# Kernel optimization log

Measured on AMD Instinct MI355X. Metric: run time of the kernel, lower is better.

The kernel has to match this reference:

```python
import math
import jax, jax.numpy as jnp
from jax import lax

D_MODEL = 2048
BATCH = 1
SEQ = 8192
DEPTH = 4
DEC_BATCH = 8
DEC_SEQ = 2048

N_EVEN = (DEPTH + 1) // 2
N_ODD = DEPTH // 2
EPS = 1e-6
D_FF = 5632
POOL_WIDTH = D_MODEL // 2
POOL_WINDOWS = (2, 4, 8, 16)
N_POOL_GROUPS = len(POOL_WINDOWS)
POOL_GROUP = POOL_WIDTH // N_POOL_GROUPS
HYENA_WIDTH = D_MODEL - POOL_WIDTH
HYENA_EMB_BANDS = 16
HYENA_EMB_DIM = 1 + 2 * HYENA_EMB_BANDS
HYENA_FILTER_ORDER = 64
HYENA_FAST_DECAY = 0.3
HYENA_SLOW_DECAY = 1.5
HYENA_TARGET = 1e-2
AB_IN = POOL_WIDTH + 3 * HYENA_WIDTH
N_HEADS = 16
N_KV_HEADS = 4
HEAD_DIM = 128
GQA_GROUP = N_HEADS // N_KV_HEADS
WINDOW = 128
BLOCK = 128
QKV_OUT = (N_HEADS + 2 * N_KV_HEADS) * HEAD_DIM
N_BUCKETS = 32
MAX_DISTANCE = 128


def rmsnorm(x, g):
    xf = x.astype(jnp.float32)
    y = xf * lax.rsqrt(jnp.mean(xf * xf, axis=-1, keepdims=True) + EPS)
    return (y * g.astype(jnp.float32)).astype(x.dtype)


def swiglu(h, w_in, w_out):
    gate, up = jnp.split(h @ w_in, 2, axis=-1)
    return (jax.nn.silu(gate) * up) @ w_out


def multiscale_pool(u, w_grp, scale):
    B, L, _ = u.shape
    uf = u.astype(jnp.float32)
    cs = jnp.concatenate([jnp.zeros((B, 1, POOL_WIDTH), jnp.float32), jnp.cumsum(uf, axis=1)], axis=1)
    t = jnp.arange(L)
    outs = []
    for g, w in enumerate(POOL_WINDOWS):
        sl = slice(g * POOL_GROUP, (g + 1) * POOL_GROUP)
        lo = jnp.clip(t - w // 2, 0, L)
        hi = jnp.clip(t + w // 2, 0, L)
        csg = cs[..., sl]
        s = jnp.take(csg, hi, axis=1) - jnp.take(csg, lo, axis=1)
        mean = s / (hi - lo).astype(jnp.float32)[None, :, None]
        outs.append(mean - uf[..., sl])
    p = jnp.stack(outs, axis=2).astype(u.dtype)
    y = jnp.einsum('blgc,gcd->blgd', p, w_grp).reshape(B, L, POOL_WIDTH)
    return y * scale


def hyena_filters(L, w1, b1, w2, b2, w3, b3, w4, b4, freq):
    f32 = jnp.float32
    t = jnp.linspace(0.0, 1.0, L, dtype=f32)[:, None]
    w = 2.0 * math.pi * jnp.arange(L, dtype=f32)[:, None] / L
    f = jnp.linspace(1e-4, HYENA_EMB_BANDS - 1, HYENA_EMB_BANDS, dtype=f32)[None, :]
    z = jnp.concatenate([t, jnp.cos(f * w), -jnp.sin(f * w)], axis=-1)
    fr = freq.astype(f32)
    h = jnp.sin(fr * (z @ w1.astype(f32) + b1.astype(f32)))
    h = jnp.sin(fr * (h @ w2.astype(f32) + b2.astype(f32)))
    h = jnp.sin(fr * (h @ w3.astype(f32) + b3.astype(f32)))
    h = h @ w4.astype(f32) + b4.astype(f32)
    min_decay = math.log(HYENA_TARGET) / HYENA_SLOW_DECAY
    max_decay = math.log(HYENA_TARGET) / HYENA_FAST_DECAY
    deltas = jnp.linspace(min_decay, max_decay, HYENA_WIDTH, dtype=f32)
    decay = jnp.exp(-t * jnp.abs(deltas)[None, :])
    h_f = h[:, :HYENA_WIDTH] * decay
    h_b = h[:, HYENA_WIDTH:] * decay
    k = jnp.concatenate([h_f, jnp.zeros((1, HYENA_WIDTH), f32), h_b[:0:-1]], axis=0)
    return k / jnp.sum(jnp.abs(k), axis=0, keepdims=True)


def hyena(u, conv_w, conv_b, w1, b1, w2, b2, w3, b3, w4, b4, freq, d_bias):
    B, L, _ = u.shape
    up = jnp.pad(u, ((0, 0), (1, 1), (0, 0)))
    uc = up[:, :-2] * conv_w[0] + up[:, 1:-1] * conv_w[1] + up[:, 2:] * conv_w[2] + conv_b
    x0, x1, v = jnp.split(uc, 3, axis=-1)
    k = hyena_filters(L, w1, b1, w2, b2, w3, b3, w4, b4, freq)
    v = (v * x1).astype(jnp.float32)
    vf = jnp.fft.rfft(v, n=2 * L, axis=1)
    kf = jnp.fft.rfft(k, axis=0)
    y = jnp.fft.irfft(vf * kf[None], n=2 * L, axis=1)[:, :L] + v * d_bias.astype(jnp.float32)
    return (y * x0.astype(jnp.float32)).astype(u.dtype)


def t5_buckets(rel):
    nb = N_BUCKETS // 2
    max_exact = nb // 2
    ret = (rel > 0).astype(jnp.int32) * nb
    n = jnp.abs(rel)
    large = max_exact + (jnp.log(jnp.maximum(n, 1).astype(jnp.float32) / max_exact)
                         / math.log(MAX_DISTANCE / max_exact) * (nb - max_exact)).astype(jnp.int32)
    large = jnp.minimum(large, nb - 1)
    return ret + jnp.where(n < max_exact, n, large)


def windowed_gqa(h, w_qkv, w_o, sink, rel_bias):
    B, L, _ = h.shape
    nb = L // BLOCK
    q, k, v = jnp.split(h @ w_qkv, [N_HEADS * HEAD_DIM, (N_HEADS + N_KV_HEADS) * HEAD_DIM], axis=-1)
    q = q.reshape(B, nb, BLOCK, N_KV_HEADS, GQA_GROUP, HEAD_DIM)

    def band(t):
        t = t.reshape(B, L, N_KV_HEADS, HEAD_DIM)
        t = jnp.pad(t, ((0, 0), (BLOCK, BLOCK), (0, 0), (0, 0))).reshape(B, nb + 2, BLOCK, N_KV_HEADS, HEAD_DIM)
        return jnp.concatenate([t[:, :-2], t[:, 1:-1], t[:, 2:]], axis=2)

    kb, vb = band(k), band(v)
    s = jnp.einsum('bnqkgd,bnpkd->bnkgqp', q, kb).astype(jnp.float32) / math.sqrt(HEAD_DIM)
    qi = jnp.arange(BLOCK)[:, None]
    pj = jnp.arange(3 * BLOCK)[None, :] - BLOCK
    rel = pj - qi
    bias = rel_bias.astype(jnp.float32)[t5_buckets(rel)]
    bias = bias.transpose(2, 0, 1).reshape(N_KV_HEADS, GQA_GROUP, BLOCK, 3 * BLOCK)
    kpos = jnp.arange(nb)[:, None] * BLOCK + pj
    valid = (jnp.abs(rel) <= WINDOW)[None] & ((kpos >= 0) & (kpos < L))[:, None, :]
    s = jnp.where(valid[None, :, None, None], s + bias, -jnp.inf)
    sink_l = sink.astype(jnp.float32).reshape(1, 1, N_KV_HEADS, GQA_GROUP, 1, 1)
    m = jnp.maximum(jnp.max(s, axis=-1, keepdims=True), sink_l)
    p = jnp.exp(s - m)
    p = p / (jnp.sum(p, axis=-1, keepdims=True) + jnp.exp(sink_l - m))
    o = jnp.einsum('bnkgqp,bnpkd->bnqkgd', p.astype(h.dtype), vb).reshape(B, L, N_HEADS * HEAD_DIM)
    return o @ w_o


def trunk(x, p):
    for layer in range(DEPTH):
        x = x + 0.5 * swiglu(rmsnorm(x, p['norm_ffn1'][layer]), p['ffn1_wi'][layer], p['ffn1_wo'][layer])
        h = rmsnorm(x, p['norm_mix'][layer])
        i = layer // 2
        if layer % 2 == 0:
            u = h @ p['ab_w_in'][i]
            ua, ub = u[..., :POOL_WIDTH], u[..., POOL_WIDTH:]
            ya = multiscale_pool(ua, p['pool_w'][i], p['pool_scale'][i])
            yb = hyena(ub, p['hy_conv_w'][i], p['hy_conv_b'][i],
                       p['hy_ff_w1'][i], p['hy_ff_b1'][i], p['hy_ff_w2'][i], p['hy_ff_b2'][i],
                       p['hy_ff_w3'][i], p['hy_ff_b3'][i], p['hy_ff_w4'][i], p['hy_ff_b4'][i],
                       p['hy_freq'][i], p['hy_d'][i])
            x = x + jnp.concatenate([ya, yb], axis=-1) @ p['ab_w_out'][i]
        else:
            x = x + windowed_gqa(h, p['attn_w_qkv'][i], p['attn_w_o'][i], p['attn_sink'][i], p['rel_bias'])
        x = x + 0.5 * swiglu(rmsnorm(x, p['norm_ffn2'][layer]), p['ffn2_wi'][layer], p['ffn2_wo'][layer])
    return rmsnorm(x, p['norm_final'])


def setup_inputs(seed: int = 0) -> dict:
    key = jax.random.key(seed)
    ks = jax.random.split(key, 32)
    f32 = jnp.float32

    def nrm(k, shape, scale):
        return jax.random.normal(k, shape, f32) * scale

    def gain(k, shape):
        return 1.0 + 0.05 * jax.random.normal(k, shape, f32)

    return {
        'x_prompt': nrm(ks[0], (BATCH, SEQ, D_MODEL), 1.0),
        'x_sample': nrm(ks[1], (DEC_BATCH, DEC_SEQ, D_MODEL), 1.0),
        'norm_ffn1': gain(ks[2], (DEPTH, D_MODEL)),
        'ffn1_wi': nrm(ks[3], (DEPTH, D_MODEL, 2 * D_FF), D_MODEL ** -0.5),
        'ffn1_wo': nrm(ks[4], (DEPTH, D_FF, D_MODEL), D_FF ** -0.5),
        'norm_mix': gain(ks[5], (DEPTH, D_MODEL)),
        'ab_w_in': nrm(ks[6], (N_EVEN, D_MODEL, AB_IN), D_MODEL ** -0.5),
        'pool_w': nrm(ks[7], (N_EVEN, N_POOL_GROUPS, POOL_GROUP, POOL_GROUP), POOL_GROUP ** -0.5),
        'pool_scale': 1.0 + 0.1 * jax.random.normal(ks[8], (N_EVEN, POOL_WIDTH), f32),
        'hy_conv_w': nrm(ks[9], (N_EVEN, 3, 3 * HYENA_WIDTH), 3 ** -0.5),
        'hy_conv_b': nrm(ks[10], (N_EVEN, 3 * HYENA_WIDTH), 0.02),
        'hy_ff_w1': nrm(ks[11], (N_EVEN, HYENA_EMB_DIM, HYENA_FILTER_ORDER), HYENA_EMB_DIM ** -0.5),
        'hy_ff_b1': nrm(ks[12], (N_EVEN, HYENA_FILTER_ORDER), 0.1),
        'hy_ff_w2': nrm(ks[13], (N_EVEN, HYENA_FILTER_ORDER, HYENA_FILTER_ORDER), HYENA_FILTER_ORDER ** -0.5),
        'hy_ff_b2': nrm(ks[14], (N_EVEN, HYENA_FILTER_ORDER), 0.1),
        'hy_ff_w3': nrm(ks[15], (N_EVEN, HYENA_FILTER_ORDER, HYENA_FILTER_ORDER), HYENA_FILTER_ORDER ** -0.5),
        'hy_ff_b3': nrm(ks[16], (N_EVEN, HYENA_FILTER_ORDER), 0.1),
        'hy_ff_w4': nrm(ks[17], (N_EVEN, HYENA_FILTER_ORDER, 2 * HYENA_WIDTH), HYENA_FILTER_ORDER ** -0.5),
        'hy_ff_b4': nrm(ks[18], (N_EVEN, 2 * HYENA_WIDTH), 0.1),
        'hy_freq': 1.0 + 0.1 * jax.random.normal(ks[19], (N_EVEN, HYENA_FILTER_ORDER), f32),
        'hy_d': nrm(ks[20], (N_EVEN, HYENA_WIDTH), 1.0),
        'ab_w_out': nrm(ks[21], (N_EVEN, D_MODEL, D_MODEL), D_MODEL ** -0.5),
        'attn_w_qkv': nrm(ks[22], (N_ODD, D_MODEL, QKV_OUT), D_MODEL ** -0.5),
        'attn_w_o': nrm(ks[23], (N_ODD, N_HEADS * HEAD_DIM, D_MODEL), (N_HEADS * HEAD_DIM) ** -0.5),
# ... rest of the reference not shown
```

## Files before the change

### kernel.hip

```cpp
#include <hip/hip_runtime.h>
#include <cstdio>
#include <cstdint>

#ifndef MK_PER_PHASE
#define MK_PER_PHASE 0
#endif

#define LAS __attribute__((address_space(3)))
#define GAS __attribute__((address_space(1)))
typedef unsigned short bf16;
typedef short bf16x8 __attribute__((ext_vector_type(8)));
typedef float f32x4 __attribute__((ext_vector_type(4)));
typedef float f32x2 __attribute__((ext_vector_type(2)));
typedef unsigned u32x4 __attribute__((ext_vector_type(4)));
typedef unsigned u32x2 __attribute__((ext_vector_type(2)));
typedef float f32x16 __attribute__((ext_vector_type(16)));

constexpr int D = 2048, DFF = 5632, T = 24576, TP = 8192, LS = 2048, NSEQ_S = 8;
constexpr int NH = 16, NKV = 4, HD = 128, QKV = 3072, ABIN = 4096, PW = 1024, HW = 1024;
constexpr float EPS = 1e-6f;
constexpr int NPHASES = 32;

constexpr size_t SZ_WI = (size_t)2 * DFF * D * 2, SZ_WO = (size_t)D * DFF * 2;
constexpr size_t SZ_FFN = SZ_WI + SZ_WO;
// ... 76 lines not shown
    __syncthreads();
    if (threadIdx.x == 0) {
        unsigned* bar = b.bar;
        __builtin_amdgcn_s_waitcnt(0);
        unsigned nloc = b.st[0], nx = b.st[1];
        if (nloc == 0u) { xcd_barrier_complete(bar, b.x, nloc, nx); b.st[0] = nloc; b.st[1] = nx; }
        const unsigned old = xb_add(&bar[XB_XSUB(b.x)], 1u);
        const unsigned gen = old / nloc;
        if (old + 1u == (gen + 1u) * nloc) {
            __builtin_amdgcn_fence(__ATOMIC_RELEASE, "agent");
            asm volatile("s_waitcnt vmcnt(0)" ::: "memory");
            const unsigned og = xb_add(&bar[XB_TOP], 1u);
            const unsigned tg = og / nx;
            if (og + 1u == (tg + 1u) * nx) xb_add(&bar[XB_TOPGEN], 1u);
            else XB_SPIN(xb_ld(&bar[XB_TOPGEN]) == tg, bar);
            __builtin_amdgcn_fence(__ATOMIC_ACQUIRE, "agent");
            xb_add(&bar[XB_XGEN(b.x)], 1u);
            asm volatile("s_waitcnt vmcnt(0)" ::: "memory");
        } else {
            XB_SPIN(xb_ld(&bar[XB_XGEN(b.x)]) == gen, bar);
            __builtin_amdgcn_fence(__ATOMIC_ACQUIRE, "agent");
            asm volatile("s_waitcnt vmcnt(0)" ::: "memory");
        }
    }
    __syncthreads();
}

namespace pg8 {
constexpr int BM = 256, BK = 64, HALF = 128, HTB = HALF * BK * 2, STAGE_BYTES = 8 * HTB, NXCD = 8, WGM = 8;
__host__ __device__ __forceinline__ int lds_byte(int r, int c) { const int st = (r >> 4) * 2 + (c >> 5), rr = r & 15, cc = c & 31, ob = rr * 64 + cc * 2; return st * 1024 + (ob ^ (((ob >> 9) & 1) << 5)); }
__host__ __device__ __forceinline__ void stage_rc(int b, int& R, int& C) { const int st = b / 1024, sb = b % 1024, swz = sb ^ (((sb >> 9) & 1) << 5); R = (st >> 1) * 16 + swz / 64; C = (st & 1) * 32 + (swz % 64) / 2; }
__host__ __device__ __forceinline__ int perm32(int rho) { const int n = rho >> 4, i = rho & 15; return 8 * (i >> 2) + 4 * n + (i & 3); }
struct Unit { int pm, pn; };
struct Gemm { const bf16* A; const bf16* Bt; int M, N, K, lda, ldb, acs; };
struct StaticOrder {
    int nM, nN, nwg, G, c, wgm, rev;
    __device__ void init(int M, int N, int G_, int c_, int rev_ = 0) { nM = M / BM; nN = N / BM; nwg = nM * nN; G = G_; c = c_; wgm = (nN == 8) ? 4 : WGM; rev = rev_; }
    __device__ bool next(int i, Unit& u) const {
        const long L = (long)i * G + c; if (L >= nwg) return false;
        int wgid = (int)L; { const int q = nwg / NXCD, r = nwg % NXCD, xcd = wgid % NXCD, off = wgid / NXCD; wgid = (xcd < r ? xcd * (q + 1) : r * (q + 1) + (xcd - r) * q) + off; }
        const int nig = wgm * nN, gid = wgid / nig, fm = gid * wgm, gsz = (nM - fm) < wgm ? (nM - fm) : wgm;
        u.pm = fm + ((wgid % nig) % gsz); u.pn = (wgid % nig) / gsz; if (rev) u.pm = nM - 1 - u.pm; return true;
    }
};
template <class Epi, bool ALIGN_EPI>
__device__ __forceinline__ void gemm_phase(LAS unsigned char* lds, const Gemm g, const StaticOrder& S, const Epi& E, const int tid) {
    const int wid = __builtin_amdgcn_readfirstlane(tid >> 6), lane = tid & 63, wr = wid >> 2, wc = wid & 3, fr = lane & 15, fq = lane >> 4;
    const int K = g.K, nt = K / BK;
    unsigned voffA[2], voffB[2];
#pragma unroll
    for (int i = 0; i < 2; ++i) { int R, C; stage_rc(tid * 16 + i * 8192, R, C); const int Rb = (R & ~31) + perm32(R & 31);
        voffA[i] = (unsigned)(R * g.lda + C) * 2u; voffB[i] = (unsigned)(Rb * g.ldb + C) * 2u; }
    const size_t kstep = (size_t)(BK * 2);
    const size_t hstepA = (size_t)HALF * g.lda * 2, hstepB = (size_t)HALF * g.ldb * 2;
    const size_t tstepA = 2 * hstepA, tstepB = 2 * hstepB;
    const unsigned ldsw = (unsigned)wid * 1024u;
    const int aoff = lds_byte(wr * 64 + fr, fq * 8), boff = lds_byte(wc * 32 + fr, fq * 8);
#define PG8_SA(b, h) (((b) * 2 + (h)) * HTB)
#define PG8_SB(b, h) ((4 + (b) * 2 + (h)) * HTB)
#define PG8_STAGE(bufoff, gbase, voff) do { _Pragma("unroll") for (int _i = 0; _i < 2; ++_i) \
        __builtin_amdgcn_global_load_lds((const unsigned*)((const char*)(gbase) + (voff)[_i]), (LAS unsigned*)(lds + (bufoff) + ldsw + _i * 8192), 16, 0, 0); } while (0)
#define PG8_LDA(dst, b, h) do { _Pragma("unroll") for (int m = 0; m < 4; ++m) _Pragma("unroll") for (int k = 0; k < 2; ++k) dst[m][k] = *(const LAS bf16x8*)(lds + PG8_SA(b, h) + aoff + m * 2048 + k * 1024); } while (0)
#define PG8_LDB(dst, b, h) do { _Pragma("unroll") for (int n = 0; n < 2; ++n) _Pragma("unroll") for (int k = 0; k < 2; ++k) dst[n][k] = *(const LAS bf16x8*)(lds + PG8_SB(b, h) + boff + n * 2048 + k * 1024); } while (0)
#define PG8_MMA(ai, bj, At, Bt) do { __builtin_amdgcn_s_setprio(1); _Pragma("unroll") for (int m = 0; m < 4; ++m) _Pragma("unroll") for (int n = 0; n < 2; ++n) _Pragma("unroll") for (int k = 0; k < 2; ++k) \
        acc[ai][bj][m][n] = __builtin_amdgcn_mfma_f32_16x16x32_bf16(Bt[n][k], At[m][k], acc[ai][bj][m][n], 0, 0, 0); __builtin_amdgcn_s_setprio(0); } while (0)
#define PG8_WAIT_V(n) asm volatile("s_waitcnt vmcnt(" #n ")" ::: "memory")
#define PG8_WAIT_L(n) asm volatile("s_waitcnt lgkmcnt(" #n ")" ::: "memory")
#define PG8_BAR __builtin_amdgcn_s_barrier()
#define PG8_SCHED __builtin_amdgcn_sched_barrier(0)
    Unit cur, nxt; int ui = 0; int rs_pm = -1;
    if (!S.next(0, cur)) return;
    f32x4 acc[2][2][4][2];
#pragma unroll
    for (int a = 0; a < 2; ++a)
#pragma unroll
        for (int b = 0; b < 2; ++b)
#pragma unroll
            for (int m = 0; m < 4; ++m)
#pragma unroll
                for (int n = 0; n < 2; ++n) acc[a][b][m][n] = (f32x4){0.f, 0.f, 0.f, 0.f};
    bf16x8 At[4][2], B0[2][2], B1[2][2];
    const char* cA = (const char*)g.A + (size_t)cur.pm * tstepA + (size_t)cur.pn * g.acs; const char* cB = (const char*)g.Bt + (size_t)cur.pn * tstepB;
    PG8_STAGE(PG8_SB(0, 0), cB, voffB); PG8_STAGE(PG8_SB(0, 1), cB + hstepB, voffB); PG8_STAGE(PG8_SA(0, 0), cA, voffA); PG8_STAGE(PG8_SA(0, 1), cA + hstepA, voffA);
    if (wr == 1) PG8_BAR;
    PG8_WAIT_V(2); PG8_BAR;
    PG8_STAGE(PG8_SB(1, 0), cB + kstep, voffB); PG8_STAGE(PG8_SA(1, 0), cA + kstep, voffA); PG8_STAGE(PG8_SB(1, 1), cB + hstepB + kstep, voffB);
    PG8_WAIT_V(6); PG8_BAR;
    for (;;) {
        const bool has_next = S.next(ui + 1, nxt);
        const char* nA = has_next ? (const char*)g.A + (size_t)nxt.pm * tstepA + (size_t)nxt.pn * g.acs : cA; const char* nB = has_next ? (const char*)g.Bt + (size_t)nxt.pn * tstepB : cB;
        for (int t = 0; t < nt; t += 2) {
            const bool last = (t == nt - 2);
            const char* a1 = cA + (size_t)(t + 1) * kstep;
            const char* a2 = last ? nA : cA + (size_t)(t + 2) * kstep; const char* b2 = last ? nB : cB + (size_t)(t + 2) * kstep;
            const char* a3 = a2 + kstep; const char* b3 = b2 + kstep;
            PG8_LDB(B0, 0, 0); PG8_LDB(B1, 0, 1); PG8_SCHED; PG8_LDA(At, 0, 0); PG8_STAGE(PG8_SA(1, 1), a1 + hstepA, voffA);
            PG8_WAIT_V(8); PG8_WAIT_L(0); PG8_BAR; PG8_MMA(0, 0, At, B0); PG8_MMA(0, 1, At, B1); PG8_BAR; PG8_SCHED;
            PG8_LDA(At, 0, 1); PG8_STAGE(PG8_SB(0, 0), b2, voffB); PG8_STAGE(PG8_SB(0, 1), b2 + hstepB, voffB); PG8_STAGE(PG8_SA(0, 0), a2, voffA);
            PG8_WAIT_V(8); PG8_WAIT_L(0); PG8_BAR; PG8_MMA(1, 0, At, B0); PG8_MMA(1, 1, At, B1); PG8_BAR; PG8_SCHED;
            PG8_LDB(B0, 1, 0); PG8_LDB(B1, 1, 1); PG8_SCHED; PG8_LDA(At, 1, 0); PG8_STAGE(PG8_SA(0, 1), a2 + hstepA, voffA);
            PG8_WAIT_V(8); PG8_WAIT_L(0); PG8_BAR; PG8_MMA(0, 0, At, B0); PG8_MMA(0, 1, At, B1); PG8_BAR; PG8_SCHED;
            PG8_LDA(At, 1, 1); PG8_STAGE(PG8_SB(1, 0), b3, voffB); PG8_STAGE(PG8_SB(1, 1), b3 + hstepB, voffB); PG8_STAGE(PG8_SA(1, 0), a3, voffA);
            PG8_WAIT_V(8); PG8_WAIT_L(0); PG8_BAR; PG8_MMA(1, 0, At, B0); PG8_MMA(1, 1, At, B1); PG8_BAR; PG8_SCHED;
        }
        if constexpr (ALIGN_EPI) { if (wr == 0) PG8_BAR; }
        E(acc, cur, wr, wc, lds, rs_pm);
        if (!has_next) break;
        cur = nxt; cA = nA; cB = nB; ++ui;
        if constexpr (ALIGN_EPI) { if (wr == 1) PG8_BAR; }
    }
    PG8_WAIT_V(0);
    if constexpr (!ALIGN_EPI) { if (wr == 0) PG8_BAR; }
    PG8_BAR;
#undef PG8_SA
#undef PG8_SB
#undef PG8_STAGE
#undef PG8_LDA
#undef PG8_LDB
#undef PG8_MMA
#undef PG8_WAIT_V
#undef PG8_WAIT_L
#undef PG8_BAR
#undef PG8_SCHED
}

__device__ __forceinline__ u32x4 zero_frag() { unsigned z_ = 0u; asm volatile("" : "+v"(z_)); return (u32x4){z_, z_, z_, z_}; }
__device__ __forceinline__ void zero_acc(f32x4& a, u32x4& zb) { asm volatile("" : "+v"(zb));
    a = __builtin_amdgcn_mfma_f32_16x16x32_bf16(__builtin_bit_cast(bf16x8, zb), __builtin_bit_cast(bf16x8, zb), (f32x4){0.f, 0.f, 0.f, 0.f}, 0, 0, 0); }
// ... 24 lines not shown
}
struct EpiSwiGLU {
    bf16* H; const float* part;
    __device__ __forceinline__ void operator()(f32x4 (&acc)[2][2][4][2], const Unit& u, int wr, int wc, LAS unsigned char* lds, int& rs_pm) const {
        int fr, fq; epi_lane(fr, fq);
        const int row0 = u.pm * BM + wr * 64 + fr, col0 = u.pn * HALF + wc * 32 + 8 * fq;
        float rs[2][4]; load_rs_cached(part, u.pm, row0, wr * 4 + wc, fr, fq, lds, rs_pm, rs);
        u32x4 zb = zero_frag();
#pragma unroll
        for (int ai = 0; ai < 2; ++ai)
#pragma unroll
            for (int m = 0; m < 4; ++m) {
                const float r = rs[ai][m], rsn = r * -1.4426950408889634f, rs2 = r * r; float o[8];
                f32x4 av[2], gu[2];
#pragma unroll
                for (int n = 0; n < 2; ++n) { av[n] = acc[ai][0][m][n] * rsn; gu[n] = acc[ai][0][m][n] * acc[ai][1][m][n]; }
#pragma unroll
                for (int n = 0; n < 2; ++n) { zero_acc(acc[ai][0][m][n], zb); zero_acc(acc[ai][1][m][n], zb); }
#pragma unroll
                for (int n = 0; n < 2; ++n)
#pragma unroll
                    for (int j = 0; j < 4; ++j) av[n][j] = __builtin_amdgcn_exp2f(av[n][j]);
#pragma unroll
                for (int n = 0; n < 2; ++n) av[n] = av[n] + 1.0f;
#pragma unroll
                for (int n = 0; n < 2; ++n)
#pragma unroll
                    for (int j = 0; j < 4; ++j) av[n][j] = __builtin_amdgcn_rcpf(av[n][j]);
#pragma unroll
                for (int n = 0; n < 2; ++n) { const f32x4 q = gu[n] * (av[n] * rs2);
#pragma unroll
                    for (int j = 0; j < 4; ++j) o[n * 4 + j] = q[j]; }
                u32x4 w; w.x = cvt_pk_bf16(o[0], o[1]); w.y = cvt_pk_bf16(o[2], o[3]); w.z = cvt_pk_bf16(o[4], o[5]); w.w = cvt_pk_bf16(o[6], o[7]);
                *(u32x4*)(H + (size_t)(row0 + ai * HALF + m * 16) * DFF + col0) = w;
            }
    }
};
struct EpiScale {
    bf16* O; int ldc; const float* part;
    __device__ __forceinline__ void operator()(f32x4 (&acc)[2][2][4][2], const Unit& u, int wr, int wc, LAS unsigned char* lds, int& rs_pm) const {
        int fr, fq; epi_lane(fr, fq);
        const int row0 = u.pm * BM + wr * 64 + fr, col0 = u.pn * BM + wc * 32 + 8 * fq;
        float rs[2][4]; load_rs_cached(part, u.pm, row0, wr * 4 + wc, fr, fq, lds, rs_pm, rs);
        u32x4 zb = zero_frag();
#pragma unroll
        for (int ai = 0; ai < 2; ++ai)
#pragma unroll
            for (int m = 0; m < 4; ++m) { const float r = rs[ai][m]; bf16* rowp = O + (size_t)(row0 + ai * HALF + m * 16) * ldc + col0;
#pragma unroll
                for (int bj = 0; bj < 2; ++bj) { const f32x4 v0 = acc[ai][bj][m][0] * r, v1 = acc[ai][bj][m][1] * r; zero_acc(acc[ai][bj][m][0], zb); zero_acc(acc[ai][bj][m][1], zb);
                    u32x4 w; w.x = cvt_pk_bf16(v0[0], v0[1]); w.y = cvt_pk_bf16(v0[2], v0[3]); w.z = cvt_pk_bf16(v1[0], v1[1]); w.w = cvt_pk_bf16(v1[2], v1[3]);
                    *(u32x4*)(rowp + bj * HALF) = w; } }
    }
};
struct EpiColScale {
    bf16* O; int ldc; const float* cs;
    __device__ __forceinline__ void operator()(f32x4 (&acc)[2][2][4][2], const Unit& u, int wr, int wc, LAS unsigned char* lds, int& rs_pm) const {
        int fr, fq; epi_lane(fr, fq);
        const int row0 = u.pm * BM + wr * 64 + fr, col0 = u.pn * BM + wc * 32 + 8 * fq;
        f32x4 sv[2][2]; u32x4 zb = zero_frag();
#pragma unroll
        for (int bj = 0; bj < 2; ++bj)
#pragma unroll
            for (int n = 0; n < 2; ++n) sv[bj][n] = *(const f32x4*)(cs + col0 + bj * HALF + 4 * n);
#pragma unroll
        for (int ai = 0; ai < 2; ++ai)
#pragma unroll
// ... 290 lines not shown
#pragma unroll
                for (int x = 0; x < 4; ++x) asum[x] += fabsf(v[x]);
                const int m = isb ? L - j : L + j;
                u32x2 w; w.x = pk2(v[0], v[1]); w.y = pk2(v[2], v[3]);
                *(u32x2*)(KT + (size_t)m * 1024 + ch) = w; } }
    }
    *(f32x4*)(kp + c4) = (f32x4){asum[0], asum[1], asum[2], asum[3]};
    if (tile == 0 && tid < 256) *(u32x2*)(KT + tid * 4) = (u32x2){0u, 0u};
    __syncthreads();
}


__device__ __forceinline__ void r_transpose_tile(const bf16* KTb, bf16* Rb, int L, int tile, LAS unsigned short* sm, int tid) {
    const int mb = tile >> 4, cb = tile & 15, m0 = mb * 64, c0 = cb * 64;
    { const int mr = tid >> 3, cq = tid & 7; const u32x4 v = *(const u32x4*)(KTb + (size_t)(m0 + mr) * 1024 + c0 + 8 * cq);
      LAS unsigned* d = (LAS unsigned*)(sm + mr * 66 + 8 * cq); d[0] = v.x; d[1] = v.y; d[2] = v.z; d[3] = v.w; }
    __syncthreads();
    { const int cc = tid >> 3, mq = tid & 7; bf16* rrow = Rb + (size_t)(c0 + cc) * 2 * L;
#pragma unroll
      for (int k = 0; k < 8; ++k) { const int mm = mq + 8 * k, m = m0 + mm; const unsigned short val = sm[mm * 66 + cc];
          if (m == 0) rrow[0] = 0; else rrow[2 * L - m] = val; } }
    __syncthreads();
}

template <int RHO> __device__ __forceinline__ bf16x8 shift_frag(const u32x4& c0, const u32x4& c1) {
    const unsigned w[8] = {c0.x, c0.y, c0.z, c0.w, c1.x, c1.y, c1.z, c1.w}; u32x4 o;
    if constexpr ((RHO & 1) == 0) { o.x = w[RHO / 2]; o.y = w[RHO / 2 + 1]; o.z = w[RHO / 2 + 2]; o.w = w[RHO / 2 + 3]; }
    else { constexpr int b = RHO / 2; o.x = __builtin_amdgcn_alignbit(w[b + 1], w[b], 16); o.y = __builtin_amdgcn_alignbit(w[b + 2], w[b + 1], 16);
           o.z = __builtin_amdgcn_alignbit(w[b + 3], w[b + 2], 16); o.w = __builtin_amdgcn_alignbit(w[b + 4], w[b + 3], 16); }
    return __builtin_bit_cast(bf16x8, o);
}

typedef unsigned u32x4a4 __attribute__((ext_vector_type(4), aligned(4)));
template <bool PROMPT, int HALF, int GSEL = -1>
__device__ __forceinline__ void conv_item(unsigned char* ws, KArgs ka, int ib, int oct, int g, LAS unsigned char* lds, int tid, int lane, int wave) {
    constexpr int L = PROMPT ? TP : LS;
    { unsigned ones_ = ~0u; asm volatile("" : "+s"(ones_)); lane = (int)__builtin_amdgcn_mbcnt_hi(ones_, __builtin_amdgcn_mbcnt_lo(ones_, 0u)); }
    const int c = oct * 8 + wave, c0 = oct * 8;
    const bf16* Rc = (const bf16*)(ws + WS_R) + (PROMPT ? (size_t)0 : (size_t)2 * TP * 1024) + (size_t)c * 2 * L + L;
    const int nn = lane & 15, kq = lane >> 4;
    const int xa = 8 * kq - 2 * nn;
    LAS unsigned char* vl = lds + wave * (33 * 528);
    { const bf16* Vg = (const bf16*)(ws + WS_VVT) + (size_t)c * T + (PROMPT ? 0 : TP + 4 * g * LS);
      __syncthreads();
#pragma unroll 4
      for (int it = 0; it < 16; ++it) { const int s_ = (it * 64 + lane) * 8; *(LAS u32x4*)(vl + (s_ >> 8) * 528 + (s_ & 255) * 2) = *(const u32x4*)(Vg + s_); }
      unsigned zz_ = 0u; asm volatile("" : "+v"(zz_));
      if (lane < 33) *(LAS u32x4*)(vl + 32 * 528 + lane * 16) = (u32x4){zz_, zz_, zz_, zz_}; }
    constexpr int NB = PROMPT ? 32 : 8, GS = PROMPT ? 16 : 4;
    const int nbv = PROMPT ? nn : (nn >> 2);
    LAS unsigned char* vcol = vl + 16 * kq + (PROMPT ? 0 : 8 * (nn & 3)) * 528;
    const int zrow = PROMPT ? 32 : 32 - 8 * (nn & 3);
    constexpr int W = (HALF == 2) ? 8 : 4, MO = (HALF == 1) ? 4 : 0;
    f32x4 acc[2][W][2];
#pragma unroll
    for (int r = 0; r < 2; ++r)
#pragma unroll
        for (int q = 0; q < W; ++q)
#pragma unroll
            for (int gg = 0; gg < 2; ++gg) acc[r][q][gg] = (f32x4){0.f, 0.f, 0.f, 0.f};
    constexpr int E0 = PROMPT ? -255 : -63, E1 = PROMPT ? -135 : -39, E2 = PROMPT ? 129 : 33, E3 = PROMPT ? 257 : 65;
    static_assert((E1 - E0) % 8 == 0 && (E2 - E1) % 8 == 0 && (E3 - E2) % 8 == 0, "segments are whole 8-step blocks");
    constexpr int DA = (HALF == 2 && GSEL < 0) ? 2 : 4;
    u32x4 rh[DA]; unsigned rl[DA];
    u32x4 F0[W], F1[W];
#define CONV_LOADA(e_, k_) do { const int xh_ = min(32 * (e_) + xa, L - 8); rh[k_] = *(const u32x4a4*)(Rc + xh_); asm volatile("" ::: "memory"); rl[k_] = *(const unsigned*)(Rc + xh_ - 2); } while (0)
#define CONV_LDF(m_, gsel_, dst_) do { const int rr_ = nbv + (gsel_) * GS + ((m_) >> 3); const int row_ = ((unsigned)rr_ < (unsigned)NB) ? rr_ : zrow; \
        dst_ = *(const LAS u32x4*)(vcol + row_ * 528 + 64 * ((m_) & 7)); } while (0)
#define CONV_MM(r0_, q_, gg_, a_, f_) acc[r0_][q_][gg_] = __builtin_amdgcn_mfma_f32_16x16x32_bf16(a_, __builtin_bit_cast(bf16x8, f_), acc[r0_][q_][gg_], 0, 0, 0)
#define CONV_STEP(j, DO0, DO1) do { const int ee_ = e + (j); \
        const u32x4 ah_ = rh[(j) % DA]; const unsigned al_ = rl[(j) % DA]; \
        CONV_LOADA(ee_ + DA, (j) % DA); \
        asm volatile("" ::: "memory"); \
        u32x4 as_; as_.x = __builtin_amdgcn_alignbit(ah_.x, al_, 16); as_.y = __builtin_amdgcn_alignbit(ah_.y, ah_.x, 16); as_.z = __builtin_amdgcn_alignbit(ah_.z, ah_.y, 16); as_.w = __builtin_amdgcn_alignbit(ah_.w, ah_.z, 16); \
        const bf16x8 a0_ = __builtin_bit_cast(bf16x8, ah_), a1_ = __builtin_bit_cast(bf16x8, as_); \
        __builtin_amdgcn_s_setprio(1); \
        if (DO0) { CONV_MM(0, 0, 0, a0_, F0[(j) % W]); CONV_MM(1, 0, 0, a1_, F0[(j) % W]); } \
        if (DO1) { CONV_MM(0, 0, 1, a0_, F1[(j) % W]); CONV_MM(1, 0, 1, a1_, F1[(j) % W]); } \
        if (DO0) CONV_LDF(ee_ + MO + W, 0, F0[(j) % W]); \
        if (DO1) CONV_LDF(ee_ + MO + W, 1, F1[(j) % W]); \
        _Pragma("unroll") for (int q_ = 1; q_ < W; ++q_) { \
            if (DO0) { CONV_MM(0, q_, 0, a0_, F0[((j) + q_) % W]); CONV_MM(1, q_, 0, a1_, F0[((j) + q_) % W]); } \
            if (DO1) { CONV_MM(0, q_, 1, a0_, F1[((j) + q_) % W]); CONV_MM(1, q_, 1, a1_, F1[((j) + q_) % W]); } } \
        __builtin_amdgcn_s_setprio(0); \
        __builtin_amdgcn_sched_barrier(0); } while (0)
#define CONV_BLOCK(DO0, DO1) do { CONV_STEP(0, DO0, DO1); CONV_STEP(1, DO0, DO1); CONV_STEP(2, DO0, DO1); CONV_STEP(3, DO0, DO1); CONV_STEP(4, DO0, DO1); CONV_STEP(5, DO0, DO1); CONV_STEP(6, DO0, DO1); CONV_STEP(7, DO0, DO1); } while (0)
    if constexpr (GSEL < 0) {
#pragma unroll
    for (int k = 0; k < DA; ++k) CONV_LOADA(E0 + k, k);
    { unsigned zz_ = 0u; asm volatile("" : "+v"(zz_));
#pragma unroll
      for (int k = 0; k < W; ++k) F1[k] = (u32x4){zz_, zz_, zz_, zz_}; }
    for (int e = E0; e < E1; e += 8) CONV_BLOCK(false, true);
    { unsigned zz_ = 0u; asm volatile("" : "+v"(zz_));
#pragma unroll
      for (int k = 0; k < W; ++k) F0[k] = (u32x4){zz_, zz_, zz_, zz_}; }
    for (int e = E1; e < E2; e += 8) CONV_BLOCK(true, true);
    for (int e = E2; e < E3; e += 8) CONV_BLOCK(true, false);
    } else if constexpr (GSEL == 0) {
#pragma unroll
    for (int k = 0; k < DA; ++k) CONV_LOADA(E1 + k, k);
    { unsigned zz_ = 0u; asm volatile("" : "+v"(zz_));
#pragma unroll
      for (int k = 0; k < W; ++k) F0[k] = (u32x4){zz_, zz_, zz_, zz_}; }
    for (int e = E1; e < E3; e += 8) CONV_BLOCK(true, false);
    } else {
#pragma unroll
    for (int k = 0; k < DA; ++k) CONV_LOADA(E0 + k, k);
    { unsigned zz_ = 0u; asm volatile("" : "+v"(zz_));
#pragma unroll
      for (int k = 0; k < W; ++k) F1[k] = (u32x4){zz_, zz_, zz_, zz_}; }
    for (int e = E0; e < E2; e += 8) CONV_BLOCK(false, true);
    }
#undef CONV_BLOCK
#undef CONV_STEP
#undef CONV_MM
#undef CONV_LDF
#undef CONV_LOADA
    __syncthreads();
    int lane2; { unsigned ones_ = ~0u; asm volatile("" : "+s"(ones_)); lane2 = (int)__builtin_amdgcn_mbcnt_hi(ones_, __builtin_amdgcn_mbcnt_lo(ones_, 0u)); }
    const int nn2 = lane2 & 15, kq2 = lane2 >> 4;
    float nsum = 0.f;
    { const float* kq_ = (const float*)(ws + WS_KPART) + ((size_t)ib * 320 + (PROMPT ? 0 : 256)) * 2048; constexpr int ntile = PROMPT ? 256 : 64;
      for (int q = lane2; q < ntile; q += 64) nsum += kq_[(size_t)q * 2048 + c] + kq_[(size_t)q * 2048 + 1024 + c];
      nsum = wave_sum(nsum); }
    const float inv = 1.0f / nsum;
    LAS float* stage = (LAS float*)lds;
    const int tid2 = wave * 64 + lane2;
    const float* dbias = ka->in[I_HD] + ib * 1024 + c0;
    const bf16* X0B = (const bf16*)(ws + WS_X0); const bf16* VVB = (const bf16*)(ws + WS_VV); bf16* AMIX = (bf16*)(ws + WS_AMIX);
    if constexpr (GSEL >= 0) {
        static_assert(PROMPT && HALF == 2, "group-half items are prompt items with all eight rho1");
        u32x4 xv8[8], vv8[8];
#pragma unroll
        for (int k = 0; k < 8; ++k) { const int row = tid2 + 512 * k, n = 16 * GSEL + (row & 15), tl = row >> 4; const int t = 256 * n + tl;
            xv8[k] = *(const u32x4*)(X0B + (size_t)t * 1024 + c0); vv8[k] = *(const u32x4*)(VVB + (size_t)t * 1024 + c0); }
#pragma unroll
        for (int q1 = 0; q1 < 8; ++q1)
#pragma unroll
            for (int r0 = 0; r0 < 2; ++r0)
#pragma unroll
                for (int j = 0; j < 4; ++j) { const int tl = 32 * q1 + 2 * (4 * kq2 + j) + r0; stage[wave * 4096 + tl * 16 + nn2] = acc[r0][q1][GSEL][j] * inv; }
        __syncthreads();
        float db[8];
#pragma unroll
        for (int q = 0; q < 8; ++q) db[q] = dbias[q];
#pragma unroll
        for (int k = 0; k < 8; ++k) { const int row = tid2 + 512 * k, n = 16 * GSEL + (row & 15), tl = row >> 4; const int t = 256 * n + tl;
            float y[8];
#pragma unroll
            for (int q = 0; q < 8; ++q) y[q] = stage[q * 4096 + row];
            const u32x4 xv = xv8[k], vv = vv8[k];
            u32x4 o;
            o.x = pk2((y[0] + bflo(vv.x) * db[0]) * bflo(xv.x), (y[1] + bfhi(vv.x) * db[1]) * bfhi(xv.x));
            o.y = pk2((y[2] + bflo(vv.y) * db[2]) * bflo(xv.y), (y[3] + bfhi(vv.y) * db[3]) * bfhi(xv.y));
            o.z = pk2((y[4] + bflo(vv.z) * db[4]) * bflo(xv.z), (y[5] + bfhi(vv.z) * db[5]) * bfhi(xv.z));
            o.w = pk2((y[6] + bflo(vv.w) * db[6]) * bflo(xv.w), (y[7] + bfhi(vv.w) * db[7]) * bfhi(xv.w));
            *(u32x4*)(AMIX + (size_t)t * D + 1024 + c0) = o; }
        __syncthreads();
    } else
#pragma unroll
    for (int h = 0; h < 2; ++h) {
        if (HALF != 2 && h != HALF) continue;
#pragma unroll
        for (int rp = 0; rp < 4; ++rp)
#pragma unroll
            for (int r0 = 0; r0 < 2; ++r0)
#pragma unroll
                for (int gg = 0; gg < 2; ++gg)
#pragma unroll
                    for (int j = 0; j < 4; ++j) { const int tl = 32 * rp + 2 * (4 * kq2 + j) + r0; stage[wave * 4096 + tl * 32 + 16 * gg + nn2] = acc[r0][(HALF == 2 ? 4 * h : 0) + rp][gg][j] * inv; }
        __syncthreads();
        float db[8];
#pragma unroll
        for (int q = 0; q < 8; ++q) db[q] = dbias[q];
#pragma unroll 2
        for (int k = 0; k < 8; ++k) { const int row = tid2 + 512 * k, n = row & 31, tl = row >> 5;
            int t; if (PROMPT) t = 256 * n + 128 * h + tl; else t = TP + (4 * g + (n & 3)) * LS + 256 * (n >> 2) + 128 * h + tl;
            float y[8];
#pragma unroll
            for (int q = 0; q < 8; ++q) y[q] = stage[q * 4096 + row];
            const u32x4 xv = *(const u32x4*)(X0B + (size_t)t * 1024 + c0), vv = *(const u32x4*)(VVB + (size_t)t * 1024 + c0);
            u32x4 o;
            o.x = pk2((y[0] + bflo(vv.x) * db[0]) * bflo(xv.x), (y[1] + bfhi(vv.x) * db[1]) * bfhi(xv.x));
            o.y = pk2((y[2] + bflo(vv.y) * db[2]) * bflo(xv.y), (y[3] + bfhi(vv.y) * db[3]) * bfhi(xv.y));
            o.z = pk2((y[4] + bflo(vv.z) * db[4]) * bflo(xv.z), (y[5] + bfhi(vv.z) * db[5]) * bfhi(xv.z));
            o.w = pk2((y[6] + bflo(vv.w) * db[6]) * bflo(xv.w), (y[7] + bfhi(vv.w) * db[7]) * bfhi(xv.w));
            *(u32x4*)(AMIX + (size_t)t * D + 1024 + c0) = o; }
        __syncthreads();
    }
}

__device__ __forceinline__ void seq_of(int t, int& s0, int& L) { if (t < TP) { s0 = 0; L = TP; } else { s0 = TP + ((t - TP) / LS) * LS; L = LS; } }
// ... 23 lines not shown
#endif
    int ph = 0;

    if (RUN(ph)) { PHASE_IDS
        for (int step = 0; step < 2; ++step) {
            if ((step == 0) != ((blockIdx.x & 1) != 0)) {
                for (int jb = blockIdx.x; jb < 640; jb += G) filter_job(ka, jb, (LAS float*)lds, tid);
            } else {
        for (int m = gw; m < T; m += NGW) {
            const float* xr = (m < TP) ? ka->in[I_XP] + (size_t)m * D : ka->in[I_XS] + (size_t)(m - TP) * D;
            const f32x4* x4 = (const f32x4*)xr + lane; float ss = 0.f; u32x2* o = (u32x2*)(XB + (size_t)m * D) + lane;
#pragma unroll
            for (int j = 0; j < 8; ++j) { const f32x4 v = x4[64 * j]; ss += (v[0] * v[0] + v[1] * v[1]) + (v[2] * v[2] + v[3] * v[3]); o[64 * j] = (u32x2){pk2(v[0], v[1]), pk2(v[2], v[3])}; }
            ss = wave_sum(ss);
            if (lane < 32) PART[(size_t)m * 32 + lane] = lane == 0 ? ss : 0.f;
        }
        cvt_slot(ka, 0, gw, NGW, lane);
            }
        }
    }
    SEAM(ph); ++ph;

    for (int l = 0; l < 4; ++l) {
        const int ib = l >> 1;
        for (int f = 0; f < 3; ++f) {
            if (f != 1) {
                if (RUN(ph)) { PHASE_IDS
                    unsigned char* fw = ws + WS_W + (size_t)(l * 2 + (f >> 1)) * SZ_FFN; pg8::Gemm g{XB, (const bf16*)fw, T, 2 * DFF, D, D, D, 0}; pg8::StaticOrder S; S.init(T, 2 * DFF, G, (int)blockIdx.x);
                    pg8::EpiSwiGLU E{HB, PART};
                    pg8::gemm_phase<pg8::EpiSwiGLU, true>(lds, g, S, E, tid);
                }
                SEAM(ph); ++ph;
                if (RUN(ph)) { PHASE_IDS
                    unsigned char* fw = ws + WS_W + (size_t)(l * 2 + (f >> 1)) * SZ_FFN; pg8::Gemm g{HB, (const bf16*)(fw + SZ_WI), T, D, DFF, DFF, DFF, 0}; pg8::StaticOrder S; S.init(T, D, G, (int)blockIdx.x, 1);
                    pg8::EpiResid E{XB, PART, 0.5f};
                    pg8::gemm_phase<pg8::EpiResid, true>(lds, g, S, E, tid);
                }
                SEAM(ph); ++ph;
            } else {
                const bool even = (l & 1) == 0;
                if (RUN(ph)) { PHASE_IDS
                    const int N = even ? ABIN : QKV; unsigned char* mixw = ws + WS_WMIX + (size_t)ib * SZ_MIX;
                    pg8::Gemm g{XB, (const bf16*)(even ? mixw : mixw + SZ_ABIN + SZ_DD + SZ_POOL), T, N, D, D, D, 0}; pg8::StaticOrder S; S.init(T, N, G, (int)blockIdx.x);
                    pg8::EpiScale E{HB, N, PART};
                    pg8::gemm_phase<pg8::EpiScale, true>(lds, g, S, E, tid);
                }
                SEAM(ph); ++ph;
                if (even) {
                    if (RUN(ph)) { PHASE_IDS
                        { const bf16* KT0 = (const bf16*)(ws + WS_KT + (size_t)ib * SZ_KT1); bf16* R0 = (bf16*)(ws + WS_R);
                          for (int tile = blockIdx.x; tile < 5120; tile += G) {
                              if (tile < 4096) r_transpose_tile(KT0, R0, TP, tile, (LAS unsigned short*)lds, tid);
                              else r_transpose_tile(KT0 + (size_t)2 * TP * 1024, R0 + (size_t)2 * TP * 1024, LS, tile - 4096, (LAS unsigned short*)lds, tid); } }
                        const float* cw = ka->in[I_HCW] + (size_t)ib * 3 * 3072; const float* cb = ka->in[I_HCB] + (size_t)ib * 3072;
                        bf16* VVT = (bf16*)(ws + WS_VVT);
                        LAS unsigned* vvl = (LAS unsigned*)lds;
                        for (int tile = blockIdx.x; tile < T / 32; tile += G) {
                          const int tok0 = tile * 32; int s0, L; seq_of(tok0, s0, L);
                          {
                            const int gq = wave & 3, th = wave >> 2, ck = gq * 32 + (lane & 31), c = ck * 8, tlocA = 16 * th + 8 * (lane >> 5), tA = tok0 + tlocA, tlA = tA - s0;
                            const u32x4 z = (u32x4){0u, 0u, 0u, 0u};
                            { const int hw = 1 << gq; float S[8] = {0, 0, 0, 0, 0, 0, 0, 0};
                              const bf16* ua = HB + (size_t)s0 * ABIN + c;
#define PREP_ROW(r) (((r) >= 0 && (r) < L) ? *(const u32x4*)(ua + (size_t)(r) * ABIN) : z)
#define PREP_ACC(S, v, sg) do { S[0] += sg bflo(v.x); S[1] += sg bfhi(v.x); S[2] += sg bflo(v.y); S[3] += sg bfhi(v.y); S[4] += sg bflo(v.z); S[5] += sg bfhi(v.z); S[6] += sg bflo(v.w); S[7] += sg bfhi(v.w); } while (0)
                              u32x4 vc[8], vin[7], vout[7];
#pragma unroll
// ... 21 lines not shown
                                    for (int x = 0; x < 4; ++x) { w0[e + x] = a0[x]; w1[e + x] = a1[x]; w2[e + x] = a2[x]; bb[e + x] = a3[x]; } }
                                u32x4 rows[10];
#pragma unroll
                                for (int q = 0; q < 10; ++q) { const int r = tlA - 1 + q; rows[q] = (r >= 0 && r < L) ? *(const u32x4*)(ub + (size_t)r * ABIN) : z; }
#pragma unroll
                                for (int j = 0; j < 8; ++j) { float uc[8];
                                    const unsigned am[4] = {rows[j].x, rows[j].y, rows[j].z, rows[j].w}, a0[4] = {rows[j + 1].x, rows[j + 1].y, rows[j + 1].z, rows[j + 1].w}, ap[4] = {rows[j + 2].x, rows[j + 2].y, rows[j + 2].z, rows[j + 2].w};
#pragma unroll
                                    for (int e = 0; e < 8; ++e) { const float xm = (e & 1) ? bfhi(am[e >> 1]) : bflo(am[e >> 1]), x0 = (e & 1) ? bfhi(a0[e >> 1]) : bflo(a0[e >> 1]), xp = (e & 1) ? bfhi(ap[e >> 1]) : bflo(ap[e >> 1]);
                                        uc[e] = xm * w0[e] + x0 * w1[e] + xp * w2[e] + bb[e]; }
                                    const size_t orow = (size_t)(tA + j) * 1024 + c;
                                    if (comp == 0) { u32x4 o; o.x = pk2(uc[0], uc[1]); o.y = pk2(uc[2], uc[3]); o.z = pk2(uc[4], uc[5]); o.w = pk2(uc[6], uc[7]); *(u32x4*)(X0B + orow) = o; }
                                    else if (comp == 1) {
#pragma unroll
                                        for (int e = 0; e < 8; ++e) x1k[j][e] = uc[e]; }
                                    else { u32x4 o; o.x = pk2(uc[0] * x1k[j][0], uc[1] * x1k[j][1]); o.y = pk2(uc[2] * x1k[j][2], uc[3] * x1k[j][3]); o.z = pk2(uc[4] * x1k[j][4], uc[5] * x1k[j][5]); o.w = pk2(uc[6] * x1k[j][6], uc[7] * x1k[j][7]);
                                        *(u32x4*)(VVB + orow) = o; LAS unsigned* dl = vvl + (tlocA + j) * 513 + ck * 4; dl[0] = o.x; dl[1] = o.y; dl[2] = o.z; dl[3] = o.w; } } }
                          }
                          __syncthreads();
                          { int l2_ = lane; asm volatile("" : "+v"(l2_)); const LAS unsigned short* vs = (const LAS unsigned short*)vvl; const int tt = l2_ & 31, cp = l2_ >> 5;
                            for (int k = 0; k < 64; ++k) { const int c = 2 * (wave * 64 + k) + cp; VVT[(size_t)c * T + tok0 + tt] = vs[tt * 1026 + c]; } }
                          __syncthreads();
                        }
                    }
                    SEAM(ph); ++ph;
                    if (RUN(ph)) {
                        { PHASE_IDS
                        { unsigned char* mixw = ws + WS_WMIX + (size_t)ib * SZ_MIX; pg8::Gemm g{PB, (const bf16*)(mixw + SZ_ABIN + SZ_DD), T, 1024, 256, 1024, 256, 512}; pg8::StaticOrder S; S.init(T, 1024, G, (int)blockIdx.x);
                          pg8::EpiColScale E{AMIX, D, ka->in[I_POOLS] + ib * 1024};
                          pg8::gemm_phase<pg8::EpiColScale, true>(lds, g, S, E, tid); }
                        }
                        { PHASE_IDS
                        for (int it = (int)blockIdx.x; it < 512; it += G) {
                            if (it < 256) { if (it & 1) conv_item<true, 2, 1>(ws, ka, ib, it >> 1, 0, lds, tid, lane, wave); else conv_item<true, 2, 0>(ws, ka, ib, it >> 1, 0, lds, tid, lane, wave); }
                            else conv_item<false, 2>(ws, ka, ib, (it - 256) >> 1, (it - 256) & 1, lds, tid, lane, wave); }
                        }
                    }
                    SEAM(ph); ++ph;
                } else {
                    if (RUN(ph)) { PHASE_IDS
                        int tab_key = -1;
                        for (int u = blockIdx.x; u < 1536; u += G) att::attn_unit(HB, AMIX, ka->in[I_SINK] + ib * 16, ka->in[I_RELB], u, lds, tid, lane, wave, tab_key);
                    }
                    SEAM(ph); ++ph;
                }
                if (RUN(ph)) { PHASE_IDS
                    unsigned char* mixw = ws + WS_WMIX + (size_t)ib * SZ_MIX; pg8::Gemm g{AMIX, (const bf16*)(even ? mixw + SZ_ABIN : mixw + SZ_ABIN + SZ_DD + SZ_POOL + SZ_QKV), T, D, D, D, D, 0}; pg8::StaticOrder S; S.init(T, D, G, (int)blockIdx.x, 1);
                    pg8::EpiResid E{XB, PART, 1.0f};
                    pg8::gemm_phase<pg8::EpiResid, true>(lds, g, S, E, tid);
                }
                SEAM(ph); ++ph;
            }
        }
    }
    if (RUN(ph)) { PHASE_IDS
        const float* gn = ka->in[I_NFIN];
        for (int m = gw; m < T; m += NGW) {
            float s = lane < 32 ? PART[(size_t)m * 32 + lane] : 0.f; s = wave_sum(s); const float rs = 1.0f / sqrtf(s * (1.0f / D) + EPS);
            f32x4* x4 = (f32x4*)(OUT + (size_t)m * D) + lane; const f32x4* g4 = (const f32x4*)gn + lane; const u32x2* xb2 = (const u32x2*)(XB + (size_t)m * D) + lane;
#pragma unroll
            for (int j = 0; j < 8; ++j) { const u32x2 xw = xb2[64 * j]; const f32x4 v = (f32x4){bflo(xw.x), bfhi(xw.x), bflo(xw.y), bfhi(xw.y)}, gg = g4[64 * j]; x4[64 * j] = v * rs * gg; }
        }
    }
#undef RUN
#undef SEAM
}

// ... 24 lines not shown
```

Baseline: 14.45 ms.

## Store SwiGLU hidden in tiled blocks and split prompt conv items by half

The SwiGLU up-projection epilogue now writes the hidden activation as contiguous 256x64 tiles instead of row-major DFF-wide rows. The down-projection GEMM reads A through a new per-K-tile stride, so each A tile load becomes one contiguous block. The aim is less strided traffic and better cache locality for the large K=5632 operand. Separately, the prompt conv items replace the group-select (GSEL) specialisation with the plain HALF=0/1 variants, which changes the load balance and accumulator footprint of that phase.

```diff
diff --git a/kernel.hip b/kernel.hip
--- a/kernel.hip
+++ b/kernel.hip
@@ -132,7 +132,7 @@
 __host__ __device__ __forceinline__ void stage_rc(int b, int& R, int& C) { const int st = b / 1024, sb = b % 1024, swz = sb ^ (((sb >> 9) & 1) << 5); R = (st >> 1) * 16 + swz / 64; C = (st & 1) * 32 + (swz % 64) / 2; }
 __host__ __device__ __forceinline__ int perm32(int rho) { const int n = rho >> 4, i = rho & 15; return 8 * (i >> 2) + 4 * n + (i & 3); }
 struct Unit { int pm, pn; };
-struct Gemm { const bf16* A; const bf16* Bt; int M, N, K, lda, ldb, acs; };
+struct Gemm { const bf16* A; const bf16* Bt; int M, N, K, lda, ldb, acs; int ktA = 0; };
 struct StaticOrder {
     int nM, nN, nwg, G, c, wgm, rev;
     __device__ void init(int M, int N, int G_, int c_, int rev_ = 0) { nM = M / BM; nN = N / BM; nwg = nM * nN; G = G_; c = c_; wgm = (nN == 8) ? 4 : WGM; rev = rev_; }
@@ -151,9 +151,9 @@
 #pragma unroll
     for (int i = 0; i < 2; ++i) { int R, C; stage_rc(tid * 16 + i * 8192, R, C); const int Rb = (R & ~31) + perm32(R & 31);
         voffA[i] = (unsigned)(R * g.lda + C) * 2u; voffB[i] = (unsigned)(Rb * g.ldb + C) * 2u; }
-    const size_t kstep = (size_t)(BK * 2);
+    const size_t kstep = (size_t)(BK * 2), kstepA = g.ktA ? (size_t)g.ktA : kstep;
     const size_t hstepA = (size_t)HALF * g.lda * 2, hstepB = (size_t)HALF * g.ldb * 2;
-    const size_t tstepA = 2 * hstepA, tstepB = 2 * hstepB;
+    const size_t tstepA = g.ktA ? (size_t)g.ktA * (size_t)nt : 2 * hstepA, tstepB = 2 * hstepB;
     const unsigned ldsw = (unsigned)wid * 1024u;
     const int aoff = lds_byte(wr * 64 + fr, fq * 8), boff = lds_byte(wc * 32 + fr, fq * 8);
 #define PG8_SA(b, h) (((b) * 2 + (h)) * HTB)
@@ -184,16 +184,16 @@
     PG8_STAGE(PG8_SB(0, 0), cB, voffB); PG8_STAGE(PG8_SB(0, 1), cB + hstepB, voffB); PG8_STAGE(PG8_SA(0, 0), cA, voffA); PG8_STAGE(PG8_SA(0, 1), cA + hstepA, voffA);
     if (wr == 1) PG8_BAR;
     PG8_WAIT_V(2); PG8_BAR;
-    PG8_STAGE(PG8_SB(1, 0), cB + kstep, voffB); PG8_STAGE(PG8_SA(1, 0), cA + kstep, voffA); PG8_STAGE(PG8_SB(1, 1), cB + hstepB + kstep, voffB);
+    PG8_STAGE(PG8_SB(1, 0), cB + kstep, voffB); PG8_STAGE(PG8_SA(1, 0), cA + kstepA, voffA); PG8_STAGE(PG8_SB(1, 1), cB + hstepB + kstep, voffB);
     PG8_WAIT_V(6); PG8_BAR;
     for (;;) {
         const bool has_next = S.next(ui + 1, nxt);
         const char* nA = has_next ? (const char*)g.A + (size_t)nxt.pm * tstepA + (size_t)nxt.pn * g.acs : cA; const char* nB = has_next ? (const char*)g.Bt + (size_t)nxt.pn * tstepB : cB;
         for (int t = 0; t < nt; t += 2) {
             const bool last = (t == nt - 2);
-            const char* a1 = cA + (size_t)(t + 1) * kstep;
-            const char* a2 = last ? nA : cA + (size_t)(t + 2) * kstep; const char* b2 = last ? nB : cB + (size_t)(t + 2) * kstep;
-            const char* a3 = a2 + kstep; const char* b3 = b2 + kstep;
+            const char* a1 = cA + (size_t)(t + 1) * kstepA;
+            const char* a2 = last ? nA : cA + (size_t)(t + 2) * kstepA; const char* b2 = last ? nB : cB + (size_t)(t + 2) * kstep;
+            const char* a3 = a2 + kstepA; const char* b3 = b2 + kstep;
             PG8_LDB(B0, 0, 0); PG8_LDB(B1, 0, 1); PG8_SCHED; PG8_LDA(At, 0, 0); PG8_STAGE(PG8_SA(1, 1), a1 + hstepA, voffA);
             PG8_WAIT_V(8); PG8_WAIT_L(0); PG8_BAR; PG8_MMA(0, 0, At, B0); PG8_MMA(0, 1, At, B1); PG8_BAR; PG8_SCHED;
             PG8_LDA(At, 0, 1); PG8_STAGE(PG8_SB(0, 0), b2, voffB); PG8_STAGE(PG8_SB(0, 1), b2 + hstepB, voffB); PG8_STAGE(PG8_SA(0, 0), a2, voffA);
@@ -284,7 +284,7 @@
 #pragma unroll
                     for (int j = 0; j < 4; ++j) o[n * 4 + j] = q[j]; }
                 u32x4 w; w.x = cvt_pk_bf16(o[0], o[1]); w.y = cvt_pk_bf16(o[2], o[3]); w.z = cvt_pk_bf16(o[4], o[5]); w.w = cvt_pk_bf16(o[6], o[7]);
-                *(u32x4*)(H + (size_t)(row0 + ai * HALF + m * 16) * DFF + col0) = w;
+                *(u32x4*)(H + (((size_t)(u.pm * (DFF / 64) + u.pn * 2 + (wc >> 1)) * BM + (wr * 64 + fr + ai * HALF + m * 16)) * 64 + (wc & 1) * 32 + 8 * fq)) = w;
             }
     }
 };
@@ -641,7 +641,7 @@
 }
 
 typedef unsigned u32x4a4 __attribute__((ext_vector_type(4), aligned(4)));
-template <bool PROMPT, int HALF, int GSEL = -1>
+template <bool PROMPT, int HALF>
 __device__ __forceinline__ void conv_item(unsigned char* ws, KArgs ka, int ib, int oct, int g, LAS unsigned char* lds, int tid, int lane, int wave) {
     constexpr int L = PROMPT ? TP : LS;
     { unsigned ones_ = ~0u; asm volatile("" : "+s"(ones_)); lane = (int)__builtin_amdgcn_mbcnt_hi(ones_, __builtin_amdgcn_mbcnt_lo(ones_, 0u)); }
@@ -670,7 +670,7 @@
             for (int gg = 0; gg < 2; ++gg) acc[r][q][gg] = (f32x4){0.f, 0.f, 0.f, 0.f};
     constexpr int E0 = PROMPT ? -255 : -63, E1 = PROMPT ? -135 : -39, E2 = PROMPT ? 129 : 33, E3 = PROMPT ? 257 : 65;
     static_assert((E1 - E0) % 8 == 0 && (E2 - E1) % 8 == 0 && (E3 - E2) % 8 == 0, "segments are whole 8-step blocks");
-    constexpr int DA = (HALF == 2 && GSEL < 0) ? 2 : 4;
+    constexpr int DA = (HALF == 2) ? 2 : 4;
     u32x4 rh[DA]; unsigned rl[DA];
     u32x4 F0[W], F1[W];
 #define CONV_LOADA(e_, k_) do { const int xh_ = min(32 * (e_) + xa, L - 8); rh[k_] = *(const u32x4a4*)(Rc + xh_); asm volatile("" ::: "memory"); rl[k_] = *(const unsigned*)(Rc + xh_ - 2); } while (0)
@@ -694,7 +694,6 @@
         __builtin_amdgcn_s_setprio(0); \
         __builtin_amdgcn_sched_barrier(0); } while (0)
 #define CONV_BLOCK(DO0, DO1) do { CONV_STEP(0, DO0, DO1); CONV_STEP(1, DO0, DO1); CONV_STEP(2, DO0, DO1); CONV_STEP(3, DO0, DO1); CONV_STEP(4, DO0, DO1); CONV_STEP(5, DO0, DO1); CONV_STEP(6, DO0, DO1); CONV_STEP(7, DO0, DO1); } while (0)
-    if constexpr (GSEL < 0) {
 #pragma unroll
     for (int k = 0; k < DA; ++k) CONV_LOADA(E0 + k, k);
     { unsigned zz_ = 0u; asm volatile("" : "+v"(zz_));
@@ -706,21 +705,6 @@
       for (int k = 0; k < W; ++k) F0[k] = (u32x4){zz_, zz_, zz_, zz_}; }
     for (int e = E1; e < E2; e += 8) CONV_BLOCK(true, true);
     for (int e = E2; e < E3; e += 8) CONV_BLOCK(true, false);
-    } else if constexpr (GSEL == 0) {
-#pragma unroll
-    for (int k = 0; k < DA; ++k) CONV_LOADA(E1 + k, k);
-    { unsigned zz_ = 0u; asm volatile("" : "+v"(zz_));
-#pragma unroll
-      for (int k = 0; k < W; ++k) F0[k] = (u32x4){zz_, zz_, zz_, zz_}; }
-    for (int e = E1; e < E3; e += 8) CONV_BLOCK(true, false);
-    } else {
-#pragma unroll
-    for (int k = 0; k < DA; ++k) CONV_LOADA(E0 + k, k);
-    { unsigned zz_ = 0u; asm volatile("" : "+v"(zz_));
-#pragma unroll
-      for (int k = 0; k < W; ++k) F1[k] = (u32x4){zz_, zz_, zz_, zz_}; }
-    for (int e = E0; e < E2; e += 8) CONV_BLOCK(false, true);
-    }
 #undef CONV_BLOCK
 #undef CONV_STEP
 #undef CONV_MM
@@ -738,36 +722,6 @@
     const int tid2 = wave * 64 + lane2;
     const float* dbias = ka->in[I_HD] + ib * 1024 + c0;
     const bf16* X0B = (const bf16*)(ws + WS_X0); const bf16* VVB = (const bf16*)(ws + WS_VV); bf16* AMIX = (bf16*)(ws + WS_AMIX);
-    if constexpr (GSEL >= 0) {
-        static_assert(PROMPT && HALF == 2, "group-half items are prompt items with all eight rho1");
-        u32x4 xv8[8], vv8[8];
-#pragma unroll
-        for (int k = 0; k < 8; ++k) { const int row = tid2 + 512 * k, n = 16 * GSEL + (row & 15), tl = row >> 4; const int t = 256 * n + tl;
-            xv8[k] = *(const u32x4*)(X0B + (size_t)t * 1024 + c0); vv8[k] = *(const u32x4*)(VVB + (size_t)t * 1024 + c0); }
-#pragma unroll
-        for (int q1 = 0; q1 < 8; ++q1)
-#pragma unroll
-            for (int r0 = 0; r0 < 2; ++r0)
-#pragma unroll
-                for (int j = 0; j < 4; ++j) { const int tl = 32 * q1 + 2 * (4 * kq2 + j) + r0; stage[wave * 4096 + tl * 16 + nn2] = acc[r0][q1][GSEL][j] * inv; }
-        __syncthreads();
-        float db[8];
-#pragma unroll
-        for (int q = 0; q < 8; ++q) db[q] = dbias[q];
-#pragma unroll
-        for (int k = 0; k < 8; ++k) { const int row = tid2 + 512 * k, n = 16 * GSEL + (row & 15), tl = row >> 4; const int t = 256 * n + tl;
-            float y[8];
-#pragma unroll
-            for (int q = 0; q < 8; ++q) y[q] = stage[q * 4096 + row];
-            const u32x4 xv = xv8[k], vv = vv8[k];
-            u32x4 o;
-            o.x = pk2((y[0] + bflo(vv.x) * db[0]) * bflo(xv.x), (y[1] + bfhi(vv.x) * db[1]) * bfhi(xv.x));
-            o.y = pk2((y[2] + bflo(vv.y) * db[2]) * bflo(xv.y), (y[3] + bfhi(vv.y) * db[3]) * bfhi(xv.y));
-            o.z = pk2((y[4] + bflo(vv.z) * db[4]) * bflo(xv.z), (y[5] + bfhi(vv.z) * db[5]) * bfhi(xv.z));
-            o.w = pk2((y[6] + bflo(vv.w) * db[6]) * bflo(xv.w), (y[7] + bfhi(vv.w) * db[7]) * bfhi(xv.w));
-            *(u32x4*)(AMIX + (size_t)t * D + 1024 + c0) = o; }
-        __syncthreads();
-    } else
 #pragma unroll
     for (int h = 0; h < 2; ++h) {
         if (HALF != 2 && h != HALF) continue;
@@ -857,7 +811,7 @@
                 }
                 SEAM(ph); ++ph;
                 if (RUN(ph)) { PHASE_IDS
-                    unsigned char* fw = ws + WS_W + (size_t)(l * 2 + (f >> 1)) * SZ_FFN; pg8::Gemm g{HB, (const bf16*)(fw + SZ_WI), T, D, DFF, DFF, DFF, 0}; pg8::StaticOrder S; S.init(T, D, G, (int)blockIdx.x, 1);
+                    unsigned char* fw = ws + WS_W + (size_t)(l * 2 + (f >> 1)) * SZ_FFN; pg8::Gemm g{HB, (const bf16*)(fw + SZ_WI), T, D, DFF, 64, DFF, 0, 256 * 64 * 2}; pg8::StaticOrder S; S.init(T, D, G, (int)blockIdx.x, 1);
                     pg8::EpiResid E{XB, PART, 0.5f};
                     pg8::gemm_phase<pg8::EpiResid, true>(lds, g, S, E, tid);
                 }
@@ -945,7 +899,7 @@
                         }
                         { PHASE_IDS
                         for (int it = (int)blockIdx.x; it < 512; it += G) {
-                            if (it < 256) { if (it & 1) conv_item<true, 2, 1>(ws, ka, ib, it >> 1, 0, lds, tid, lane, wave); else conv_item<true, 2, 0>(ws, ka, ib, it >> 1, 0, lds, tid, lane, wave); }
+                            if (it < 256) { if (it & 1) conv_item<true, 1>(ws, ka, ib, it >> 1, 0, lds, tid, lane, wave); else conv_item<true, 0>(ws, ka, ib, it >> 1, 0, lds, tid, lane, wave); }
                             else conv_item<false, 2>(ws, ka, ib, (it - 256) >> 1, (it - 256) & 1, lds, tid, lane, wave); }
                         }
                     }
```

Result: no change. 14.36 ms (median of 3 runs) (-0.6%).
